# Kernel optimization log

Hardware: AMD Instinct MI355X
Metric: run time of the kernel (lower is better)

## Reference

```python
"""Hybrid bidirectional encoder trunk: DEPTH layers, each laid out as
  macaron half-step SwiGLU FFN -> parallel-branch token mixing (MLA + bidirectional GLA,
  merged by per-channel sigmoid gates, one output projection) -> macaron half-step SwiGLU FFN.
Every sub-layer uses sandwich RMSNorm: pre-norm on its input and post-norm on its output,
and the post-norm output is what gets added to the residual.
The same parameter arrays process two request groups:
  x_prompt (BATCH, SEQ, D_MODEL)          -> y_prompt (BATCH, SEQ, D_MODEL)
  x_sample (DEC_BATCH, DEC_SEQ, D_MODEL)  -> y_sample (DEC_BATCH, DEC_SEQ, D_MODEL)
"""
import jax, jax.numpy as jnp
from jax import lax
import numpy as np

D_MODEL = 1024
BATCH = 1
SEQ = 16384
DEPTH = 4
DEC_BATCH = 2
DEC_SEQ = 16384

MLA_HEADS = 8
NOPE_DIM = 64
ROPE_DIM = 32
QK_DIM = NOPE_DIM + ROPE_DIM
MLA_V_DIM = 64
Q_LORA = 256
KV_LORA = 128
MLA_WIDTH = MLA_HEADS * MLA_V_DIM
ROPE_THETA = 10000.0
Q_BLOCK = 128
GLA_HEADS = 4
GLA_KEY = D_MODEL // 2
GLA_VAL = D_MODEL
GLA_DK = GLA_KEY // GLA_HEADS
GLA_DV = GLA_VAL // GLA_HEADS
GATE_RANK = 16
GATE_NORM = 16.0
CHUNK = 64
D_FF = 2816
EPS = 1e-6
P_IN = Q_LORA + KV_LORA + ROPE_DIM + 2 * GLA_KEY + GLA_VAL + 2 * GATE_RANK + GLA_VAL + 2 * D_MODEL


def _rmsnorm(x, g):
    xf = x.astype(jnp.float32)
    y = xf * lax.rsqrt(jnp.mean(xf * xf, axis=-1, keepdims=True) + EPS)
    return (y * g.astype(jnp.float32)).astype(x.dtype)


def _swiglu(u, w_in, w_out):
    a, b = jnp.split(u @ w_in, 2, axis=-1)
    return (jax.nn.silu(a) * b) @ w_out


def _rope_tables(s):
    inv_freq = 1.0 / (ROPE_THETA ** (jnp.arange(0, ROPE_DIM, 2, dtype=jnp.float32) / ROPE_DIM))
    ang = jnp.arange(s, dtype=jnp.float32)[:, None] * inv_freq[None, :]
    return jnp.cos(ang)[:, None, :], jnp.sin(ang)[:, None, :]


def _rope(x, cos, sin):
    half = ROPE_DIM // 2
    c, s = cos.astype(x.dtype), sin.astype(x.dtype)
    x1, x2 = x[..., :half], x[..., half:]
    return jnp.concatenate([x1 * c - x2 * s, x2 * c + x1 * s], axis=-1)


def _mla(cq, ckv, kpe, q_norm_g, w_uq, kv_norm_g, w_ukv):
    b, s, _ = cq.shape
    cos, sin = _rope_tables(s)
    q = (_rmsnorm(cq, q_norm_g) @ w_uq).reshape(b, s, MLA_HEADS, QK_DIM)
    q = jnp.concatenate([q[..., :NOPE_DIM], _rope(q[..., NOPE_DIM:], cos, sin)], axis=-1)
    kv = (_rmsnorm(ckv, kv_norm_g) @ w_ukv).reshape(b, s, MLA_HEADS, NOPE_DIM + MLA_V_DIM)
    k_nope, v = kv[..., :NOPE_DIM], kv[..., NOPE_DIM:]
    k_pe = _rope(kpe[:, :, None, :], cos, sin)
    k = jnp.concatenate([k_nope, jnp.broadcast_to(k_pe, (b, s, MLA_HEADS, ROPE_DIM))], axis=-1)
    scale = QK_DIM ** -0.5
    nq = s // Q_BLOCK
    qb = q.reshape(b, nq, Q_BLOCK, MLA_HEADS, QK_DIM).transpose(1, 0, 2, 3, 4)

    def attend(q_blk):
        sc = jnp.einsum('bqhd,bkhd->bhqk', q_blk, k).astype(jnp.float32) * scale
        p = jax.nn.softmax(sc, axis=-1).astype(v.dtype)
        return jnp.einsum('bhqk,bkhd->bqhd', p, v)

    o = lax.map(attend, qb)
    return o.transpose(1, 0, 2, 3, 4).reshape(b, s, MLA_WIDTH)


def _gla_chunked(q, k, v, g):
    b, s, h, dk = q.shape
    dv = v.shape[-1]
    n = s // CHUNK
    to_c = lambda t: t.reshape(b, n, CHUNK, h, t.shape[-1]).transpose(0, 3, 1, 2, 4)
    q, k, v, g = to_c(q), to_c(k), to_c(v), to_c(g)
    cb = jnp.cumsum(g, axis=3)
    cb_last = cb[:, :, :, -1:, :]
    q_t = q * jnp.exp(cb)
    k_t = k * jnp.exp(-cb)
    k_s = k * jnp.exp(cb_last - cb)
    mask = jnp.tril(jnp.ones((CHUNK, CHUNK), dtype=bool))
    att = jnp.where(mask, jnp.einsum('bhncd,bhned->bhnce', q_t, k_t), 0.0)
    o_intra = jnp.einsum('bhnce,bhnev->bhncv', att, v)
    u = jnp.einsum('bhncd,bhncv->bhndv', k_s, v)
    decay = jnp.exp(cb_last[:, :, :, 0, :])

    def step(state, inp):
        d, uc = inp
        return d[..., None] * state + uc, state

    init = jnp.zeros((b, h, dk, dv), jnp.float32)
    _, s_prev = lax.scan(step, init, (jnp.moveaxis(decay, 2, 0), jnp.moveaxis(u, 2, 0)))
    s_prev = jnp.moveaxis(s_prev, 0, 2)
    o = o_intra + jnp.einsum('bhncd,bhndv->bhncv', q_t, s_prev)
    return o.transpose(0, 2, 3, 1, 4).reshape(b, s, h, dv)


def _gla(gq, gk, gv, ga, gog, wa2_f, ba_f, wa2_b, ba_b, norm_g):
    b, s, _ = gq.shape
    f32 = jnp.float32
    q = gq.reshape(b, s, GLA_HEADS, GLA_DK).astype(f32) * (GLA_DK ** -0.5)
    k = gk.reshape(b, s, GLA_HEADS, GLA_DK).astype(f32)
    v = gv.reshape(b, s, GLA_HEADS, GLA_DV).astype(f32)
    ga_f, ga_b = ga[..., :GATE_RANK], ga[..., GATE_RANK:]
    g_f = (jax.nn.log_sigmoid((ga_f @ wa2_f + ba_f).astype(f32)) / GATE_NORM).reshape(b, s, GLA_HEADS, GLA_DK)
    g_b = (jax.nn.log_sigmoid((ga_b @ wa2_b + ba_b).astype(f32)) / GATE_NORM).reshape(b, s, GLA_HEADS, GLA_DK)
    fl = lambda t: jnp.flip(t, axis=1)
    o = _gla_chunked(q, k, v, g_f) + fl(_gla_chunked(fl(q), fl(k), fl(v), fl(g_b)))
    o = _rmsnorm(o, norm_g)
    o = o * jax.nn.silu(gog.reshape(b, s, GLA_HEADS, GLA_DV).astype(f32))
    return o.reshape(b, s, GLA_VAL).astype(gq.dtype)


def _split_in(z):
    sizes = (Q_LORA, KV_LORA, ROPE_DIM, GLA_KEY, GLA_KEY, GLA_VAL, 2 * GATE_RANK, GLA_VAL, 2 * D_MODEL)
    idx = np.cumsum(sizes)[:-1].tolist()
    return jnp.split(z, idx, axis=-1)


def _trunk(x, ffn1_pre_g, ffn1_w_in, ffn1_w_out, ffn1_post_g, mix_pre_g, w_in,
           q_norm_g, w_uq, kv_norm_g, w_ukv, w_oa, gla_wa2_f, gla_ba_f, gla_wa2_b, gla_ba_b,
           gla_norm_g, w_ob, w_out, mix_post_g, ffn2_pre_g, ffn2_w_in, ffn2_w_out, ffn2_post_g):
    for l in range(DEPTH):
        x = x + 0.5 * _rmsnorm(_swiglu(_rmsnorm(x, ffn1_pre_g[l]), ffn1_w_in[l], ffn1_w_out[l]), ffn1_post_g[l])
        u = _rmsnorm(x, mix_pre_g[l])
        cq, ckv, kpe, gq, gk, gv, ga, gog, bg = _split_in(u @ w_in[l])
        o_a = _mla(cq, ckv, kpe, q_norm_g[l], w_uq[l], kv_norm_g[l], w_ukv[l]) @ w_oa[l]
        o_b = _gla(gq, gk, gv, ga, gog, gla_wa2_f[l], gla_ba_f[l], gla_wa2_b[l], gla_ba_b[l], gla_norm_g[l]) @ w_ob[l]
        gate = jax.nn.sigmoid(bg)
        merged = gate[..., :D_MODEL] * o_a + gate[..., D_MODEL:] * o_b
        x = x + _rmsnorm(merged @ w_out[l], mix_post_g[l])
        x = x + 0.5 * _rmsnorm(_swiglu(_rmsnorm(x, ffn2_pre_g[l]), ffn2_w_in[l], ffn2_w_out[l]), ffn2_post_g[l])
    return x


def setup_inputs(seed: int = 0) -> dict:
    key = jax.random.key(seed)
    ks = iter(jax.random.split(key, 32))
    nrm = lambda shape, fan_in: jax.random.normal(next(ks), shape, jnp.float32) * (fan_in ** -0.5)
    gain = lambda n: 1.0 + 0.05 * jax.random.normal(next(ks), (DEPTH, n), jnp.float32)
    bias = lambda n: 0.01 * jax.random.normal(next(ks), (DEPTH, n), jnp.float32)
    return {
        "x_prompt": jax.random.normal(next(ks), (BATCH, SEQ, D_MODEL), jnp.float32),
        "x_sample": jax.random.normal(next(ks), (DEC_BATCH, DEC_SEQ, D_MODEL), jnp.float32),
        "ffn1_pre_g": gain(D_MODEL),
        "ffn1_w_in": nrm((DEPTH, D_MODEL, 2 * D_FF), D_MODEL),
        "ffn1_w_out": nrm((DEPTH, D_FF, D_MODEL), D_FF),
        "ffn1_post_g": gain(D_MODEL),
        "mix_pre_g": gain(D_MODEL),
        "w_in": nrm((DEPTH, D_MODEL, P_IN), D_MODEL),
        "q_norm_g": gain(Q_LORA),
        "w_uq": nrm((DEPTH, Q_LORA, MLA_HEADS * QK_DIM), Q_LORA),
        "kv_norm_g": gain(KV_LORA),
        "w_ukv": nrm((DEPTH, KV_LORA, MLA_HEADS * (NOPE_DIM + MLA_V_DIM)), KV_LORA),
        "w_oa": nrm((DEPTH, MLA_WIDTH, D_MODEL), MLA_WIDTH),
        "gla_wa2_f": nrm((DEPTH, GATE_RANK, GLA_KEY), GATE_RANK),
        "gla_ba_f": bias(GLA_KEY),
        "gla_wa2_b": nrm((DEPTH, GATE_RANK, GLA_KEY), GATE_RANK),
        "gla_ba_b": bias(GLA_KEY),
        "gla_norm_g": gain(GLA_DV),
        "w_ob": nrm((DEPTH, GLA_VAL, D_MODEL), GLA_VAL),
        "w_out": nrm((DEPTH, D_MODEL, D_MODEL), D_MODEL),
        "mix_post_g": gain(D_MODEL),
        "ffn2_pre_g": gain(D_MODEL),
        "ffn2_w_in": nrm((DEPTH, D_MODEL, 2 * D_FF), D_MODEL),
        "ffn2_w_out": nrm((DEPTH, D_FF, D_MODEL), D_FF),
        "ffn2_post_g": gain(D_MODEL),
    }


def reference(x_prompt, x_sample, ffn1_pre_g, ffn1_w_in, ffn1_w_out, ffn1_post_g, mix_pre_g, w_in,
              q_norm_g, w_uq, kv_norm_g, w_ukv, w_oa, gla_wa2_f, gla_ba_f, gla_wa2_b, gla_ba_b,
              gla_norm_g, w_ob, w_out, mix_post_g, ffn2_pre_g, ffn2_w_in, ffn2_w_out, ffn2_post_g):
    y_prompt = _trunk(x_prompt, ffn1_pre_g, ffn1_w_in, ffn1_w_out, ffn1_post_g, mix_pre_g, w_in,
                      q_norm_g, w_uq, kv_norm_g, w_ukv, w_oa, gla_wa2_f, gla_ba_f, gla_wa2_b, gla_ba_b,
                      gla_norm_g, w_ob, w_out, mix_post_g, ffn2_pre_g, ffn2_w_in, ffn2_w_out, ffn2_post_g)
    y_sample = _trunk(x_sample, ffn1_pre_g, ffn1_w_in, ffn1_w_out, ffn1_post_g, mix_pre_g, w_in,
                      q_norm_g, w_uq, kv_norm_g, w_ukv, w_oa, gla_wa2_f, gla_ba_f, gla_wa2_b, gla_ba_b,
                      gla_norm_g, w_ob, w_out, mix_post_g, ffn2_pre_g, ffn2_w_in, ffn2_w_out, ffn2_post_g)
    return (y_prompt, y_sample)
```

## Files before the change

kernel.hip:

```cpp
#include <hip/hip_runtime.h>
#include <hip/hip_cooperative_groups.h>
#include <cstdio>
namespace cg = cooperative_groups;

typedef unsigned short u16;
typedef short bf16x8 __attribute__((ext_vector_type(8)));
typedef short s16x4 __attribute__((ext_vector_type(4)));
typedef float f32x16 __attribute__((ext_vector_type(16)));
typedef __bf16 bf2_t __attribute__((ext_vector_type(2)));
typedef float f2_t __attribute__((ext_vector_type(2)));
typedef unsigned u32x4 __attribute__((ext_vector_type(4)));
#define DI __device__ __forceinline__
#define MFMA(a, b, c) __builtin_amdgcn_mfma_f32_32x32x16_bf16((a), (b), (c), 0, 0, 0)

constexpr int SEQ = 16384;
constexpr int NSEQ = 3;
constexpr int MALL = SEQ * NSEQ;
constexpr int DM = 1024;
constexpr int DFF = 2816;
constexpr int NFF2 = 5632;
constexpr int PIN = 5568;
constexpr int ZLD = 5632;
constexpr int Z_CQ = 0, Z_CKV = 256, Z_KPE = 384, Z_GQ = 416, Z_GK = 928, Z_GV = 1440, Z_GA = 2464, Z_GOG = 2496, Z_BG = 3520;
constexpr float EPS = 1e-6f;
// ... 4 lines not shown
constexpr size_t W_IN = W_FFN1_OUT + (size_t)DM * DFF;
constexpr size_t W_UQ = W_IN + (size_t)ZLD * DM;
constexpr size_t W_KN = W_UQ + (size_t)768 * 256;
constexpr size_t W_V = W_KN + (size_t)512 * 128;
constexpr size_t W_OA = W_V + (size_t)512 * 128;
constexpr size_t W_OB = W_OA + (size_t)DM * 512;
constexpr size_t W_OUT = W_OB + (size_t)DM * DM;
constexpr size_t W_FFN2_IN = W_OUT + (size_t)DM * DM;
constexpr size_t W_FFN2_OUT = W_FFN2_IN + (size_t)NFF2 * DM;
constexpr size_t W_END = W_FFN2_OUT + (size_t)DM * DFF;

constexpr size_t al256(size_t x) { return (x + 255) & ~(size_t)255; }
constexpr size_t OFF_WB = 0;
constexpr size_t OFF_ROPE = al256(OFF_WB + W_END * 2);
constexpr size_t OFF_H = al256(OFF_ROPE + (size_t)SEQ * 32 * 4);
constexpr size_t OFF_Y = al256(OFF_H + (size_t)MALL * DM * 2);
constexpr size_t OFF_ACT = al256(OFF_Y + (size_t)MALL * DM * 2);
constexpr size_t OFF_Z = OFF_ACT;
constexpr size_t OFF_Q = al256(OFF_Z + (size_t)SEQ * ZLD * 2);
constexpr size_t OFF_KN = al256(OFF_Q + (size_t)SEQ * 768 * 2);
constexpr size_t OFF_VT = al256(OFF_KN + (size_t)SEQ * 512 * 2);
constexpr size_t OFF_KPE = al256(OFF_VT + (size_t)SEQ * 512 * 2);
constexpr size_t OFF_OA = al256(OFF_KPE + (size_t)SEQ * 32 * 2);
constexpr size_t OFF_MIXEND = al256(OFF_OA + (size_t)SEQ * 512 * 2);
constexpr size_t OFF_ACTEND = al256(OFF_ACT + (size_t)MALL * DFF * 2);
static_assert(OFF_MIXEND <= OFF_ACTEND, "mixer scratch must fit in act");
constexpr size_t OFF_ST = OFF_ACTEND;
constexpr size_t OFF_DEC = al256(OFF_ST + (size_t)NCHUNK * 4 * 2 * 256 * 128 * 2);
constexpr size_t OFF_GC = al256(OFF_DEC + (size_t)NCHUNK * 4 * 2 * 128 * 4);
constexpr size_t OFF_OG = al256(OFF_GC + (size_t)2 * SEQ * 512 * 4);
constexpr size_t OFF_MG = al256(OFF_OG + (size_t)SEQ * DM * 2);
constexpr size_t OFF_END = al256(OFF_MG + (size_t)SEQ * DM * 2);
constexpr size_t OFF_BAR = OFF_END;
static_assert(OFF_BAR + 16384 <= (size_t)768 * 1024 * 1024, "workspace overflow");

struct Params {
  const float* in[25];
  float* out;
  char* ws;
};

DI unsigned pk2(float a, float b) { f2_t v = {a, b}; return __builtin_bit_cast(unsigned, __builtin_convertvector(v, bf2_t)); }
DI u16 f2bf(float a) { return (u16)(pk2(a, 0.f) & 0xffffu); }
DI float bf2f(u16 v) { return __uint_as_float(((unsigned)v) << 16); }
DI float bflo(unsigned v) { return __uint_as_float(v << 16); }
DI float bfhi(unsigned v) { return __uint_as_float(v & 0xffff0000u); }
DI float wave_sum(float v) {
#pragma unroll
  for (int o = 32; o >= 1; o >>= 1) v += __shfl_xor(v, o);
  return v;
}
DI int opaque_tid() { int t = threadIdx.x; asm volatile("" : "+v"(t)); return t; }
DI const float* in_ptr(const Params& p, int k) { asm volatile("" : "+s"(k)); return p.in[k]; }
DI int crow(int i, int h) { return (i & 3) + 8 * (i >> 2) + 4 * h; }
DI float sigmoidf_(float x) { return 1.f / (1.f + __expf(-x)); }
DI float siluf_(float x) { return x / (1.f + __expf(-x)); }


#define XB_TMO      128
#define XB_XCNT(j)  (256  + 64 * (j))
#define XB_XSUB(j)  (1280 + 64 * (j))
#define XB_XGEN(j)  (2304 + 64 * (j))
#define XB_TOP      3328
#define XB_TOPGEN   3392
#define XCD_BAR_WORDS 3456
#define XB_SPIN_CAP (1u << 18)
#define LAS __attribute__((address_space(3)))

__device__ __forceinline__ unsigned xb_ld(unsigned* p)              { return __hip_atomic_load(p, __ATOMIC_RELAXED, __HIP_MEMORY_SCOPE_AGENT); }
__device__ __forceinline__ unsigned xb_add(unsigned* p, unsigned v) { return __hip_atomic_fetch_add(p, v, __ATOMIC_RELAXED, __HIP_MEMORY_SCOPE_AGENT); }
__device__ __forceinline__ unsigned xb_xcc_id() { return (unsigned)__builtin_amdgcn_s_getreg((3 << 11) | 20) & 0xFu; }
#define XB_SPIN(cond, bar) do { unsigned _sp = 0; while (cond) { __builtin_amdgcn_s_sleep(1); \
    if ((++_sp & 255u) == 0u) { if (xb_ld(&(bar)[XB_TMO])) break; if (_sp > XB_SPIN_CAP) { atomicAdd(&(bar)[XB_TMO], 1u); break; } } } } while (0)

struct XcdBarrier {
    unsigned* bar; unsigned x;
    volatile LAS unsigned* st;
};

__device__ __forceinline__ XcdBarrier xcd_barrier_post(unsigned* bar, volatile LAS unsigned* st) {
    XcdBarrier b; b.bar = bar; b.x = xb_xcc_id(); b.st = st;
    if (threadIdx.x == 0) (void)xb_add(&bar[XB_XCNT(b.x)], 1u);
    return b;
}
__device__ __forceinline__ void xcd_barrier_complete(unsigned* bar, unsigned x, unsigned& nloc, unsigned& nx) {
    const unsigned G = gridDim.x * gridDim.y * gridDim.z;
    unsigned sum, cnt, mine, sp = 0u;
    for (;;) {
        sum = 0u; cnt = 0u; mine = 0u;
#pragma unroll
        for (unsigned j = 0; j < 16; ++j) { const unsigned c = xb_ld(&bar[XB_XCNT(j)]); sum += c; cnt += (c > 0u) ? 1u : 0u; mine = (j == x) ? c : mine; }
        if (sum == G) break;
        __builtin_amdgcn_s_sleep(1);
        if ((++sp & 255u) == 0u) { if (xb_ld(&bar[XB_TMO])) break; if (sp > XB_SPIN_CAP) { atomicAdd(&bar[XB_TMO], 1u); break; } }
    }
    nloc = mine > 0u ? mine : 1u; nx = cnt > 0u ? cnt : 1u;
}

__device__ __forceinline__ void xcd_barrier(const XcdBarrier& b) {
    asm volatile("s_waitcnt vmcnt(0)" ::: "memory");
    __syncthreads();
    int tid0_ = threadIdx.x; asm volatile("" : "+v"(tid0_));
    if (tid0_ == 0) {
        unsigned* bar = b.bar; asm volatile("" : "+s"(bar));
        unsigned bx_ = b.x; asm volatile("" : "+s"(bx_));
        __builtin_amdgcn_s_waitcnt(0);
// ... 166 lines not shown
  for (int k = 0; k < NK; ++k) {
    const int row = k * RPI + rr;
    u32x4 v = *(const u32x4*)(reg + row * 144 + ch * 16);
    rowfn(row, ch * 8, v, pre[k]);
  }
}

DI void tile_coords(int id, int MT, int NT, int& tm, int& tn) {
  const int per = 32 * NT;
  const int sr = id / per, rem = id - sr * per;
  tn = rem >> 5;
  tm = sr * 32 + (rem & 31);
}

#define EPI_LOOP                                   \
  _Pragma("unroll") for (int mi = 0; mi < 4; ++mi) \
  _Pragma("unroll") for (int ni = 0; ni < 2; ++ni) \
  _Pragma("unroll") for (int i = (__builtin_amdgcn_sched_barrier(0), 0); i < 16; ++i)

constexpr int SMEM_BYTES = 74752;

__global__ void __launch_bounds__(256, 2) fwd_megakernel(Params p) {
  cg::grid_group grid = cg::this_grid();
  __shared__ __attribute__((aligned(16))) char smem_raw[SMEM_BYTES];
  u16* smem = (u16*)smem_raw;
  const int G = gridDim.x;
  int bid = blockIdx.x;
  __shared__ uint4 xb_words;
  if (threadIdx.x == 0) xb_words = make_uint4(0u, 0u, 0u, 0u);
  __syncthreads();
  XcdBarrier xb = xcd_barrier_post((unsigned*)(p.ws + OFF_BAR), (volatile LAS unsigned*)&xb_words);

  char* ws = p.ws;
#define Wb ((u16*)(ws + OFF_WB))
#define ropec ((float*)(ws + OFF_ROPE))
#define ropes (((float*)(ws + OFF_ROPE)) + SEQ * 16)
#define Hb ((u16*)(ws + OFF_H))
#define Yb ((u16*)(ws + OFF_Y))
#define ACT ((u16*)(ws + OFF_ACT))
#define Z ((u16*)(ws + OFF_Z))
#define Qb ((u16*)(ws + OFF_Q))
#define KN ((u16*)(ws + OFF_KN))
#define VT ((u16*)(ws + OFF_VT))
#define KPE ((u16*)(ws + OFF_KPE))
#define OA ((u16*)(ws + OFF_OA))
#define ST ((u16*)(ws + OFF_ST))
#define DEC ((float*)(ws + OFF_DEC))
#define GC ((float*)(ws + OFF_GC))
#define OG ((u16*)(ws + OFF_OG))
#define MG ((u16*)(ws + OFF_MG))
  float* X = p.out;

  auto convert_weights = [&](int l) __attribute__((always_inline)) {
    const int t = opaque_tid();
    const int lane = t & 63, w = t >> 6, r = lane & 31, h = lane >> 5;
    const int wm = w >> 1, wn = w & 1;
    (void)lane; (void)r; (void)h; (void)wm; (void)wn;
    float* tile = (float*)smem_raw;
    for (int mat = 0; mat < 11; ++mat) {
      const float* src; int K, N; size_t dst; int map; const float* ksc = nullptr;
      switch (mat) {
        case 0: src = in_ptr(p, 3) + (size_t)l * DM * NFF2; K = DM; N = NFF2; dst = W_FFN1_IN; map = 1; break;
        case 1: src = in_ptr(p, 4) + (size_t)l * DFF * DM; K = DFF; N = DM; dst = W_FFN1_OUT; map = 0; break;
        case 2: src = in_ptr(p, 7) + (size_t)l * DM * PIN; K = DM; N = PIN; dst = W_IN; map = 0; break;
        case 3: src = in_ptr(p, 9) + (size_t)l * 256 * 768; K = 256; N = 768; dst = W_UQ; map = 0; ksc = in_ptr(p, 8) + l * 256; break;
        case 4: src = in_ptr(p, 11) + (size_t)l * 128 * 1024; K = 128; N = 1024; dst = W_KN; map = 2; ksc = in_ptr(p, 10) + l * 128; break;
        case 5: src = in_ptr(p, 12) + (size_t)l * 512 * DM; K = 512; N = DM; dst = W_OA; map = 0; break;
        case 6: src = in_ptr(p, 18) + (size_t)l * DM * DM; K = DM; N = DM; dst = W_OB; map = 0; break;
        case 7: src = in_ptr(p, 19) + (size_t)l * DM * DM; K = DM; N = DM; dst = W_OUT; map = 0; break;
        case 8: src = in_ptr(p, 22) + (size_t)l * DM * NFF2; K = DM; N = NFF2; dst = W_FFN2_IN; map = 1; break;
        case 9: src = in_ptr(p, 23) + (size_t)l * DFF * DM; K = DFF; N = DM; dst = W_FFN2_OUT; map = 0; break;
        default: src = nullptr; K = DM; N = 64; dst = W_IN + (size_t)PIN * DM; map = 3; break;
      }
      const int kt_n = K / 64, nt_n = N / 64;
      for (int id = bid; id < kt_n * nt_n; id += G) {
        const int kt = id % kt_n, nt = id / kt_n;
        const int k0 = kt * 64, n0 = nt * 64;
        __syncthreads();
        if (map != 3) {
#pragma unroll
          for (int i = 0; i < 4; ++i) {
            const int kk = (t >> 4) + 16 * i, nn = (t & 15) * 4;
            float4 v = *(const float4*)(src + (size_t)(k0 + kk) * N + n0 + nn);
            float sc = ksc ? ksc[k0 + kk] : 1.f;
            tile[kk * 65 + nn + 0] = v.x * sc; tile[kk * 65 + nn + 1] = v.y * sc;
            tile[kk * 65 + nn + 2] = v.z * sc; tile[kk * 65 + nn + 3] = v.w * sc;
          }
        }
        __syncthreads();
        const int nl = t >> 2, kc = (t & 3) * 16;
        const int n = n0 + nl;
        size_t drow;
        if (map == 0) drow = dst + (size_t)n * K;
        else if (map == 1) { const int isb = n >= DFF; const int j = n - isb * DFF; drow = dst + (size_t)((j >> 5) * 64 + isb * 32 + (j & 31)) * K; }
        else if (map == 2) { const int hd = n >> 7, cc = n & 127; drow = (cc < 64) ? (W_KN + (size_t)(hd * 64 + cc) * K) : (W_V + (size_t)(hd * 64 + cc - 64) * K); }
        else drow = dst + (size_t)nl * K;
        unsigned o[8];
#pragma unroll
        for (int j = 0; j < 8; ++j) {
          float a = (map == 3) ? 0.f : tile[(kc + 2 * j) * 65 + nl];
          float b = (map == 3) ? 0.f : tile[(kc + 2 * j + 1) * 65 + nl];
          o[j] = pk2(a, b);
        }
        uint4* dp = (uint4*)(Wb + drow + k0 + kc);
        dp[0] = make_uint4(o[0], o[1], o[2], o[3]);
        dp[1] = make_uint4(o[4], o[5], o[6], o[7]);
      }
    }
  };

  auto rn_pass = [&](int mode, float coef, const float* post_g, const float* pre_g) __attribute__((always_inline)) {
    const int t = opaque_tid();
    const int lane = t & 63, w = t >> 6, r = lane & 31, h = lane >> 5;
    const int wm = w >> 1, wn = w & 1;
    (void)lane; (void)r; (void)h; (void)wm; (void)wn;
    typedef float f4v __attribute__((ext_vector_type(4)));
    typedef unsigned u2v __attribute__((ext_vector_type(2)));
    const int gw = bid * 4 + w, nw = G * 4;
    constexpr int RB = 4;
    f4v pg[4], qg[4];
#pragma unroll
    for (int i = 0; i < 4; ++i) {
      pg[i] = (mode == 1) ? *(const f4v*)(post_g + lane * 4 + 256 * i) : (f4v){0.f, 0.f, 0.f, 0.f};
      qg[i] = pre_g ? *(const f4v*)(pre_g + lane * 4 + 256 * i) : (f4v){0.f, 0.f, 0.f, 0.f};
    }
    for (int row0 = gw; row0 < MALL; row0 += RB * nw) {
      f4v xv[RB][4];
      u2v yu[RB][4];
#pragma unroll
      for (int j = 0; j < RB; ++j) {
        int row = row0 + j * nw;
        if (row >= MALL) row = row0;
        const float* xs;
        if (mode == 0) xs = (row < SEQ) ? (in_ptr(p, 0) + (size_t)row * DM) : (in_ptr(p, 1) + (size_t)(row - SEQ) * DM);
        else xs = X + (size_t)row * DM;
#pragma unroll
        for (int i = 0; i < 4; ++i) xv[j][i] = *(const f4v*)(xs + lane * 4 + 256 * i);
        if (mode == 1) {
#pragma unroll
          for (int i = 0; i < 4; ++i) yu[j][i] = *(const u2v*)(Yb + (size_t)row * DM + lane * 4 + 256 * i);
        }
      }
#pragma unroll
      for (int j = 0; j < RB; ++j) {
        const int row = row0 + j * nw;
        if (row < MALL) {
          if (mode == 1) {
            float yv[16];
            float ss = 0.f;
#pragma unroll
            for (int i = 0; i < 4; ++i) {
              yv[4 * i + 0] = bflo(yu[j][i][0]); yv[4 * i + 1] = bfhi(yu[j][i][0]);
              yv[4 * i + 2] = bflo(yu[j][i][1]); yv[4 * i + 3] = bfhi(yu[j][i][1]);
            }
#pragma unroll
            for (int i = 0; i < 16; ++i) ss += yv[i] * yv[i];
            ss = wave_sum(ss);
            const float ry = rsqrtf(ss * (1.f / DM) + EPS) * coef;
#pragma unroll
            for (int i = 0; i < 4; ++i)
#pragma unroll
              for (int k = 0; k < 4; ++k) xv[j][i][k] += yv[4 * i + k] * ry * pg[i][k];
          }
#pragma unroll
          for (int i = 0; i < 4; ++i) *(f4v*)(X + (size_t)row * DM + lane * 4 + 256 * i) = xv[j][i];
          if (pre_g) {
            float ss = 0.f;
#pragma unroll
            for (int i = 0; i < 4; ++i)
#pragma unroll
              for (int k = 0; k < 4; ++k) ss += xv[j][i][k] * xv[j][i][k];
            ss = wave_sum(ss);
            const float rx = rsqrtf(ss * (1.f / DM) + EPS);
#pragma unroll
            for (int i = 0; i < 4; ++i) {
              u2v o;
              o[0] = pk2(xv[j][i][0] * rx * qg[i][0], xv[j][i][1] * rx * qg[i][1]);
              o[1] = pk2(xv[j][i][2] * rx * qg[i][2], xv[j][i][3] * rx * qg[i][3]);
              *(u2v*)(Hb + (size_t)row * DM + lane * 4 + 256 * i) = o;
            }
          }
        }
      }
    }
  };

  auto ffn_in = [&](size_t woff) __attribute__((always_inline)) {
    const int t = opaque_tid();
    const int lane = t & 63, w = t >> 6, r = lane & 31, h = lane >> 5;
    const int wm = w >> 1, wn = w & 1;
    (void)lane; (void)r; (void)h; (void)wm; (void)wn;
    const int MT = MALL / 256, NT = NFF2 / 128;
    for (int id = bid; id < MT * NT; id += G) {
      int tm, tn; tile_coords(id, MT, NT, tm, tn);
      const int m0 = tm * 256, n0 = tn * 128;
      Acc c; acc_zero(c);
      gemm_kloop(Hb + (size_t)m0 * DM, DM, Wb + woff + (size_t)n0 * DM, DM, DM, smem, c);
#ifdef DUP_KLOOP
      acc_zero(c);
      gemm_kloop(Hb + (size_t)m0 * DM, DM, Wb + woff + (size_t)n0 * DM, DM, DM, smem, c);
#endif
      const int jb0 = ((n0 + wn * 64) >> 6) * 32;
      const unsigned obase = (unsigned)((m0 + wm * 128) * DFF + jb0);
      epi_store<1>(smem,
        [&](int mi, int ni, int i) { return siluf_(c.a[mi][0][i]) * c.a[mi][1][i]; },
        [&](int row, int col, u32x4 v) { *(u32x4*)(ACT + obase + (unsigned)(row * DFF + col)) = v; });
    }
  };
  auto gemm_plain = [&](const u16* A, int lda, int K, const u16* Bt, u16* C, int ldc, int M, int N) __attribute__((always_inline)) {
    const int t = opaque_tid();
    const int lane = t & 63, w = t >> 6, r = lane & 31, h = lane >> 5;
    const int wm = w >> 1, wn = w & 1;
    (void)lane; (void)r; (void)h; (void)wm; (void)wn;
    const int MT = M / 256, NT = N / 128;
    for (int id = bid; id < MT * NT; id += G) {
      int tm, tn; tile_coords(id, MT, NT, tm, tn);
      const int m0 = tm * 256, n0 = tn * 128;
      Acc c; acc_zero(c);
      gemm_kloop(A + (size_t)m0 * lda, lda, Bt + (size_t)n0 * K, K, K, smem, c);
      const unsigned obase = (unsigned)((m0 + wm * 128) * ldc + n0 + wn * 64);
      epi_store<2>(smem,
        [&](int mi, int ni, int i) { return c.a[mi][ni][i]; },
        [&](int row, int col, u32x4 v) { *(u32x4*)(C + obase + (unsigned)(row * ldc + col)) = v; });
    }
  };

  auto prep_phase = [&](int l) __attribute__((always_inline)) {
    int pb_ = bid; asm volatile("" : "+s"(pb_));
    const int t = opaque_tid();
    const int lane = t & 63, w = t >> 6, r = lane & 31, h = lane >> 5;
    const int wm = w >> 1, wn = w & 1;
    (void)lane; (void)r; (void)h; (void)wm; (void)wn;
    float* sc = (float*)(smem_raw + 2 * GEMM_LDS);
    const int NQ = 64 * 6, NK = 64 * 4, NV = 2 * 128, NPE = 64, NG1 = NCHUNK * 4;
    const float qscale = 0.10206207261596577f * 1.4426950408889634f;
    {
      for (int id = pb_; id < NG1; id += G) {
        const int t = opaque_tid();
        const int lane = t & 63, w = t >> 6, r = lane & 31, h = lane >> 5;
        const int wm = w >> 1, wn = w & 1;
        (void)lane; (void)r; (void)h; (void)wm; (void)wn;
        const int n = id >> 2, hd = id & 3;
        const int t0 = n * 64;
        u16* ksT = smem;
        u16* vT = smem + 2 * 128 * LROW;
        u16* sk = vT;
        float* sga = (float*)(smem_raw + 55296);
        __syncthreads();
        {
          const int cc = t >> 2, part = t & 3;
          const u16* kp = Z + (size_t)(t0 + cc) * ZLD + Z_GK + hd * 128 + part * 32;
#pragma unroll
          for (int j = 0; j < 4; ++j) *(u32x4*)(sk + cc * 128 + part * 32 + j * 8) = *(const u32x4*)(kp + j * 8);
          u32x4 gv = *(const u32x4*)(Z + (size_t)(t0 + cc) * ZLD + Z_GA + part * 8);
#pragma unroll
          for (int k = 0; k < 4; ++k) { sga[cc * 32 + part * 8 + 2 * k] = bflo(gv[k]); sga[cc * 32 + part * 8 + 2 * k + 1] = bfhi(gv[k]); }
        }
        __syncthreads();
        {
          const int dir = t >> 7, d = t & 127;
          const float* wa2 = (dir ? in_ptr(p, 15) : in_ptr(p, 13)) + (size_t)l * 16 * 512 + hd * 128 + d;
          const float ba = ((dir ? in_ptr(p, 16) : in_ptr(p, 14)) + (size_t)l * 512)[hd * 128 + d];
          float wcol[16];
#pragma unroll
          for (int rr = 0; rr < 16; ++rr) wcol[rr] = wa2[rr * 512];
          const float* gar = sga + dir * 16;
          float tot = 0.f;
          for (int cc = 0; cc < 64; ++cc) {
            float pre = ba;
#pragma unroll
            for (int rr = 0; rr < 16; ++rr) pre += gar[cc * 32 + rr] * wcol[rr];
            tot += (fminf(pre, 0.f) - __logf(1.f + __expf(-fabsf(pre)))) * (1.f / 16.f);
          }
          DEC[((size_t)(n * 4 + hd) * 2 + dir) * 128 + d] = __expf(tot);
          float* gc = GC + (size_t)dir * SEQ * 512 + (size_t)t0 * 512 + hd * 128 + d;
          float cb = 0.f;
          u16* krow_out = ksT + (dir * 128 + d) * LROW;
          for (int ci = 0; ci < 64; ++ci) {
            const int cc = dir ? (63 - ci) : ci;
            float pre = ba;
// ... 100 lines not shown
      }
      for (int q = (pb_ + G - ((NQ + NK) % G)) % G; q < NV; q += G) {
        const int t = opaque_tid();
        const int lane = t & 63, w = t >> 6, r = lane & 31, h = lane >> 5;
        const int wm = w >> 1, wn = w & 1;
        (void)lane; (void)r; (void)h; (void)wm; (void)wn;
        const int tm = q & 1, tn = q >> 1;
        const int m0 = tm * 256, n0 = tn * 128;
        __syncthreads();
        row_scales(Z + (size_t)n0 * ZLD + Z_CKV, ZLD, 128, sc, 128);
        Acc c; acc_zero(c);
        gemm_kloop(Wb + W_V + (size_t)m0 * 128, 128, Z + (size_t)n0 * ZLD + Z_CKV, ZLD, 128, smem, c);
        {
          const unsigned obase = (unsigned)((m0 + wm * 128) * SEQ + n0 + wn * 64);
          epi_store<2>(smem,
            [&](int mi, int ni, int i) { return c.a[mi][ni][i] * sc[wn * 64 + ni * 32 + r]; },
            [&](int row, int col, u32x4 v) { *(u32x4*)(VT + obase + (unsigned)(row * SEQ + col)) = v; });
        }
      }
      for (int q = (pb_ + G - ((NQ + NK + NV) % G)) % G; q < NPE; q += G) {
        const int t = opaque_tid();
        const int lane = t & 63, w = t >> 6, r = lane & 31, h = lane >> 5;
        const int wm = w >> 1, wn = w & 1;
        (void)lane; (void)r; (void)h; (void)wm; (void)wn;
        const int tok = q * 256 + t;
        const u16* src = Z + (size_t)tok * ZLD + Z_KPE;
        float v[32];
#pragma unroll
        for (int j = 0; j < 4; ++j) {
          uint4 u = *(const uint4*)(src + j * 8);
          unsigned uu[4] = {u.x, u.y, u.z, u.w};
#pragma unroll
          for (int k = 0; k < 4; ++k) { v[j * 8 + 2 * k] = bflo(uu[k]); v[j * 8 + 2 * k + 1] = bfhi(uu[k]); }
        }
        float o[32];
#pragma unroll
        for (int i = 0; i < 16; ++i) {
          const float cs = ropec[tok * 16 + i], sn = ropes[tok * 16 + i];
          o[i] = v[i] * cs - v[i + 16] * sn;
          o[i + 16] = v[i + 16] * cs + v[i] * sn;
        }
#pragma unroll
        for (int j = 0; j < 4; ++j) {
          uint4 u;
          u.x = pk2(o[j * 8 + 0], o[j * 8 + 1]); u.y = pk2(o[j * 8 + 2], o[j * 8 + 3]);
          u.z = pk2(o[j * 8 + 4], o[j * 8 + 5]); u.w = pk2(o[j * 8 + 6], o[j * 8 + 7]);
          *(uint4*)(KPE + (size_t)tok * 32 + j * 8) = u;
        }
      }
    }
  };

  auto attn_phase = [&](int mode) __attribute__((always_inline)) {
    const int t = opaque_tid();
    const int lane = t & 63, w = t >> 6, r = lane & 31, h = lane >> 5;
    const int wm = w >> 1, wn = w & 1;
    (void)lane; (void)r; (void)h; (void)wm; (void)wn;
    if (mode & 1) for (int id = bid; id < 512; id += G) {
      const int e = id * 256 + t;
      const int d2 = e & 63, v = (e >> 6) & 255, dir = (e >> 14) & 1, hd = e >> 15;
      float s0 = 0.f, s1 = 0.f;
      const size_t eoff = (size_t)v * 128 + 2 * d2;
      for (int i0 = 0; i0 < NCHUNK; i0 += 16) {
        unsigned uu[16];
        float2 dd[16];
#pragma unroll
        for (int j = 0; j < 16; ++j) {
          const int n = dir ? (NCHUNK - 1 - (i0 + j)) : (i0 + j);
          const size_t base = ((size_t)(n * 4 + hd) * 2 + dir);
          uu[j] = *(const unsigned*)(ST + base * 32768 + eoff);
          dd[j] = *(const float2*)(DEC + base * 128 + 2 * d2);
        }
#pragma unroll
        for (int j = 0; j < 16; ++j) {
          const int n = dir ? (NCHUNK - 1 - (i0 + j)) : (i0 + j);
          const size_t base = ((size_t)(n * 4 + hd) * 2 + dir);
          *(unsigned*)(ST + base * 32768 + eoff) = pk2(s0, s1);
          s0 = dd[j].x * s0 + bflo(uu[j]);
          s1 = dd[j].y * s1 + bfhi(uu[j]);
        }
      }
    }
    constexpr int KROW = 104;
    constexpr int VR = 68;
    constexpr int ABUF = 64 * KROW + 64 * VR;
    u16* sK = smem;
    u16* sV = smem + 64 * KROW;
    if (mode & 2) for (int id = bid; id < 8 * 64; id += G) {
      const int hd = id & 7, qb = id >> 3;
      const int q0 = qb * 256 + w * 64;
      bf16x8 bq[2][6];
#pragma unroll
      for (int qt = 0; qt < 2; ++qt)
#pragma unroll
        for (int ks = 0; ks < 6; ++ks) bq[qt][ks] = *(const bf16x8*)(Qb + (size_t)(q0 + qt * 32 + r) * 768 + hd * 96 + ks * 16 + h * 8);
      f32x16 O[2][2];
#pragma unroll
      for (int j = 0; j < 2; ++j)
#pragma unroll
        for (int qt = 0; qt < 2; ++qt)
#pragma unroll
          for (int k = 0; k < 16; ++k) O[j][qt][k] = 0.f;
      float m[2] = {0.f, 0.f}, lsum[2] = {0.f, 0.f};
      const int kr = t >> 2, kc = t & 3;
      const u16* knp = KN + (size_t)kr * 512 + hd * 64 + kc * 16;
      const u16* kpp = KPE + (size_t)kr * 32 + kc * 8;
// ... 82 lines not shown
            for (int kt = 0; kt < 2; ++kt)
#pragma unroll
              for (int k = 0; k < 16; ++k) S[kt][qt][k] -= delta;
          }
          float ps = 0.f;
#pragma unroll
          for (int kt = 0; kt < 2; ++kt)
#pragma unroll
            for (int k = 0; k < 16; ++k) { S[kt][qt][k] = __builtin_amdgcn_exp2f(S[kt][qt][k]); ps += S[kt][qt][k]; }
          lsum[qt] += ps;
#pragma unroll
          for (int s2 = 0; s2 < 4; ++s2) {
            const int kt = s2 >> 1, sx = s2 & 1;
            unsigned pw[4];
#pragma unroll
            for (int j = 0; j < 4; ++j) pw[j] = pk2(S[kt][qt][8 * sx + 2 * j], S[kt][qt][8 * sx + 2 * j + 1]);
            pf[qt][s2] = __builtin_bit_cast(bf16x8, make_uint4(pw[0], pw[1], pw[2], pw[3]));
          }
        }
#pragma unroll
        for (int s2 = 0; s2 < 4; ++s2) {
          const int kt = s2 >> 1, sx = s2 & 1;
#pragma unroll
          for (int dt = 0; dt < 2; ++dt) {
            const u16* vp = cV + (dt * 32 + r) * VR + kt * 32 + 16 * sx + 4 * h;
            uint2 lo = *(const uint2*)(vp);
            uint2 hi = *(const uint2*)(vp + 8);
            bf16x8 fv = __builtin_bit_cast(bf16x8, make_uint4(lo.x, lo.y, hi.x, hi.y));
            O[dt][0] = MFMA(fv, pf[0][s2], O[dt][0]);
            O[dt][1] = MFMA(fv, pf[1][s2], O[dt][1]);
          }
        }
        cur ^= 1;
        __syncthreads();
      }
#pragma unroll
      for (int qt = 0; qt < 2; ++qt) {
        const float lt = lsum[qt] + __shfl_xor(lsum[qt], 32);
        const float inv = 1.f / lt;
#pragma unroll
        for (int dt = 0; dt < 2; ++dt)
#pragma unroll
          for (int g4 = 0; g4 < 4; ++g4) {
            uint2 o;
            o.x = pk2(O[dt][qt][4 * g4 + 0] * inv, O[dt][qt][4 * g4 + 1] * inv);
            o.y = pk2(O[dt][qt][4 * g4 + 2] * inv, O[dt][qt][4 * g4 + 3] * inv);
            *(uint2*)(OA + (size_t)(q0 + qt * 32 + r) * 512 + hd * 64 + dt * 32 + 8 * g4 + 4 * h) = o;
          }
      }
    }
  };

  auto gla_out_phase = [&](int l) __attribute__((always_inline)) {
    const int t = opaque_tid();
    const int lane = t & 63, w = t >> 6, r = lane & 31, h = lane >> 5;
    const int wm = w >> 1, wn = w & 1;
    (void)lane; (void)r; (void)h; (void)wm; (void)wn;
    constexpr int QROW = 136;
    u16* sQ = smem;
    u16* sKt = smem + 64 * QROW;
    u16* sVT = smem + 2 * 64 * QROW;
    float* sred = (float*)(smem + 2 * 64 * QROW + 256 * LROW);
    u16* sO = smem;
    constexpr int OROW = 264;
    const float qs = 0.08838834764831845f;
    const int cs = w & 1, vh = w >> 1;
    for (int id = bid; id < NCHUNK * 4; id += G) {
      const int n = id >> 2, hd = id & 3;
      const int t0 = n * 64;
      __syncthreads();
      {
        const int cc = t & 63, part = t >> 6;
#pragma unroll
        for (int q = 0; q < 8; ++q) {
          const int cg8 = (part * 8 + q) * 8;
          uint4 v = *(const uint4*)(Z + (size_t)(t0 + cc) * ZLD + Z_GV + hd * 256 + cg8);
          unsigned u[4] = {v.x, v.y, v.z, v.w};
#pragma unroll
          for (int j = 0; j < 4; ++j) {
            sVT[(cg8 + 2 * j) * LROW + cc] = (u16)(u[j] & 0xffffu);
            sVT[(cg8 + 2 * j + 1) * LROW + cc] = (u16)(u[j] >> 16);
          }
        }
      }
      f32x16 acc[4];
#pragma unroll
      for (int j = 0; j < 4; ++j)
#pragma unroll
        for (int k = 0; k < 16; ++k) acc[j][k] = 0.f;
      for (int dir = 0; dir < 2; ++dir) {
        __syncthreads();
        {
          const int cc = t >> 2, dp = (t & 3) * 32;
          const u16* qp = Z + (size_t)(t0 + cc) * ZLD + Z_GQ + hd * 128 + dp;
          const u16* kp = Z + (size_t)(t0 + cc) * ZLD + Z_GK + hd * 128 + dp;
          const float* gp = GC + (size_t)dir * SEQ * 512 + (size_t)(t0 + cc) * 512 + hd * 128 + dp;
#pragma unroll
          for (int j = 0; j < 4; ++j) {
            uint4 qv = *(const uint4*)(qp + j * 8);
            uint4 kv = *(const uint4*)(kp + j * 8);
            float4 g0 = *(const float4*)(gp + j * 8);
            float4 g1 = *(const float4*)(gp + j * 8 + 4);
            const float gg[8] = {g0.x, g0.y, g0.z, g0.w, g1.x, g1.y, g1.z, g1.w};
            const unsigned qu[4] = {qv.x, qv.y, qv.z, qv.w};
            const unsigned ku[4] = {kv.x, kv.y, kv.z, kv.w};
            unsigned qo[4], ko[4];
// ... 60 lines not shown
          __builtin_amdgcn_sched_barrier(0);
#pragma unroll
          for (int ks = 0; ks < 4; ++ks) { bf16x8 fbq = *(const bf16x8*)(bqp + (kb * 4 + ks) * 16); acc[mt] = MFMA(fs[bb & 1][ks], fbq, acc[mt]); }
          __builtin_amdgcn_sched_barrier(0);
        }
      }
      float ss = 0.f;
#pragma unroll
      for (int mt = 0; mt < 4; ++mt)
#pragma unroll
        for (int k = 0; k < 16; ++k) ss += acc[mt][k] * acc[mt][k];
      ss += __shfl_xor(ss, 32);
      if (h == 0) sred[vh * 64 + cs * 32 + r] = ss;
      __syncthreads();
      const float rs = rsqrtf((sred[cs * 32 + r] + sred[64 + cs * 32 + r]) * (1.f / 256.f) + EPS);
#pragma unroll
      for (int mt = 0; mt < 4; ++mt)
#pragma unroll
        for (int g4 = 0; g4 < 4; ++g4) {
          uint2 o;
          o.x = pk2(acc[mt][4 * g4 + 0] * rs, acc[mt][4 * g4 + 1] * rs);
          o.y = pk2(acc[mt][4 * g4 + 2] * rs, acc[mt][4 * g4 + 3] * rs);
          *(uint2*)(sO + (cs * 32 + r) * OROW + vh * 128 + mt * 32 + 8 * g4 + 4 * h) = o;
        }
      __syncthreads();
      {
        const int t3 = opaque_tid();
        const int cc = t3 >> 2, vp0 = (t3 & 3) * 64;
        const float* ng = in_ptr(p, 17) + (size_t)l * 256;
        u32x4 gvp[8];
#pragma unroll
        for (int j = 0; j < 8; ++j) gvp[j] = *(const u32x4*)(Z + (size_t)(t0 + cc) * ZLD + Z_GOG + hd * 256 + vp0 + j * 8);
        __builtin_amdgcn_sched_barrier(0);
#pragma unroll
        for (int j = 0; j < 8; ++j) {
          const int v0 = vp0 + j * 8;
          uint4 ov = *(const uint4*)(sO + cc * OROW + v0);
          uint4 gv = make_uint4(gvp[j][0], gvp[j][1], gvp[j][2], gvp[j][3]);
          float4 n0 = *(const float4*)(ng + v0), n1 = *(const float4*)(ng + v0 + 4);
          const float nn[8] = {n0.x, n0.y, n0.z, n0.w, n1.x, n1.y, n1.z, n1.w};
          const unsigned ou[4] = {ov.x, ov.y, ov.z, ov.w};
          const unsigned gu[4] = {gv.x, gv.y, gv.z, gv.w};
          unsigned res[4];
#pragma unroll
          for (int k = 0; k < 4; ++k)
            res[k] = pk2(bflo(ou[k]) * nn[2 * k] * siluf_(bflo(gu[k])), bfhi(ou[k]) * nn[2 * k + 1] * siluf_(bfhi(gu[k])));
          *(uint4*)(OG + (size_t)(t0 + cc) * DM + hd * 256 + v0) = make_uint4(res[0], res[1], res[2], res[3]);
        }
      }
    }
  };

  auto merge_phase = [&]() __attribute__((always_inline)) {
    const int t = opaque_tid();
    const int lane = t & 63, w = t >> 6, r = lane & 31, h = lane >> 5;
    const int wm = w >> 1, wn = w & 1;
    (void)lane; (void)r; (void)h; (void)wm; (void)wn;
    const int MT = SEQ / 256, NT = DM / 128;
    for (int id = bid; id < MT * NT; id += G) {
      int tm, tn; tile_coords(id, MT, NT, tm, tn);
      const int m0 = tm * 256, n0 = tn * 128;
      Acc c; acc_zero(c);
      gemm_kloop(OA + (size_t)m0 * 512, 512, Wb + W_OA + (size_t)n0 * 512, 512, 512, smem, c);
      {
        const unsigned zbase = (unsigned)((m0 + wm * 128) * ZLD + Z_BG + n0 + wn * 64);
        const unsigned obase = (unsigned)((m0 + wm * 128) * DM + n0 + wn * 64);
        epi_store_pre<2, 1>(smem,
          [&](int mi, int ni, int i) { return c.a[mi][ni][i]; },
          [&](int row, int col, int q) { return *(const u32x4*)(Z + zbase + (unsigned)(row * ZLD + col)); },
          [&](int row, int col, u32x4 v, const u32x4* pre) {
            const u32x4 g = pre[0];
            u32x4 o;
#pragma unroll
            for (int k = 0; k < 4; ++k) o[k] = pk2(bflo(v[k]) * sigmoidf_(bflo(g[k])), bfhi(v[k]) * sigmoidf_(bfhi(g[k])));
            *(u32x4*)(MG + obase + (unsigned)(row * DM + col)) = o;
          });
      }
      acc_zero(c);
      gemm_kloop(OG + (size_t)m0 * DM, DM, Wb + W_OB + (size_t)n0 * DM, DM, DM, smem, c);
      {
        const int t2 = opaque_tid();
        const int wm2 = t2 >> 7, wn2 = (t2 >> 6) & 1;
        const unsigned zbase = (unsigned)((m0 + wm2 * 128) * ZLD + Z_BG + DM + n0 + wn2 * 64);
        const unsigned obase = (unsigned)((m0 + wm2 * 128) * DM + n0 + wn2 * 64);
        epi_store_pre<2, 2>(smem,
          [&](int mi, int ni, int i) { return c.a[mi][ni][i]; },
          [&](int row, int col, int q) {
            return q == 0 ? *(const u32x4*)(Z + zbase + (unsigned)(row * ZLD + col))
                          : *(const u32x4*)(MG + obase + (unsigned)(row * DM + col));
          },
          [&](int row, int col, u32x4 v, const u32x4* pre) {
            const u32x4 g = pre[0], pm = pre[1];
            u32x4 o;
#pragma unroll
            for (int k = 0; k < 4; ++k)
              o[k] = pk2(bflo(pm[k]) + bflo(v[k]) * sigmoidf_(bflo(g[k])), bfhi(pm[k]) + bfhi(v[k]) * sigmoidf_(bfhi(g[k])));
            *(u32x4*)(MG + obase + (unsigned)(row * DM + col)) = o;
          });
      }
    }
  };

  for (int i = bid * 256 + opaque_tid(); i < SEQ * 16; i += G * 256) {
    const int pos = i >> 4, j = i & 15;
    const float inv_freq = exp2f(-(float)j * 0.8304820237218406f);
    const float angf = (float)pos * inv_freq;
    double a = (double)angf;
    const double twopi = 6.283185307179586476925286766559;
    a -= twopi * rint(a / twopi);
    const float af = (float)a;
    ropec[i] = __cosf(af);
    ropes[i] = __sinf(af);
  }
  convert_weights(0);
  rn_pass(0, 0.f, nullptr, in_ptr(p, 2));
  grid.sync();

  for (int l = 0; l < 4; ++l) {
    asm volatile("" : "+s"(bid));
    ffn_in(W_FFN1_IN);
#ifdef DUP_FFNIN
    xcd_barrier(xb);
    ffn_in(W_FFN1_IN);
#endif
    xcd_barrier(xb);
    gemm_plain(ACT, DFF, DFF, Wb + W_FFN1_OUT, Yb, DM, MALL, DM);
    xcd_barrier(xb);
    rn_pass(1, 0.5f, in_ptr(p, 5) + l * DM, in_ptr(p, 6) + l * DM);
    xcd_barrier(xb);
    for (int s = 0; s < NSEQ; ++s) {
      asm volatile("" : "+s"(bid));
      gemm_plain(Hb + (size_t)s * SEQ * DM, DM, DM, Wb + W_IN, Z, ZLD, SEQ, ZLD);
      xcd_barrier(xb);
      prep_phase(l);
#ifdef DUP_PREP
      xcd_barrier(xb);
      prep_phase(l);
#endif
      xcd_barrier(xb);
      attn_phase(1);
      xcd_barrier(xb);
      int bpar_ = bid; asm volatile("" : "+s"(bpar_));
      if (bpar_ & 1) { attn_phase(2); gla_out_phase(l); }
      else { gla_out_phase(l); attn_phase(2); }
      xcd_barrier(xb);
      merge_phase();
      xcd_barrier(xb);
      gemm_plain(MG, DM, DM, Wb + W_OUT, Yb + (size_t)s * SEQ * DM, DM, SEQ, DM);
      xcd_barrier(xb);
    }
    rn_pass(1, 1.0f, in_ptr(p, 20) + l * DM, in_ptr(p, 21) + l * DM);
    xcd_barrier(xb);
    ffn_in(W_FFN2_IN);
    xcd_barrier(xb);
    gemm_plain(ACT, DFF, DFF, Wb + W_FFN2_OUT, Yb, DM, MALL, DM);
    xcd_barrier(xb);
    rn_pass(1, 0.5f, in_ptr(p, 24) + l * DM, (l < 3) ? (in_ptr(p, 2) + (l + 1) * DM) : nullptr);
    if (l < 3) convert_weights(l + 1);
    xcd_barrier(xb);
  }
}

extern "C" void kernel_launch(void* const* d_in, const int* in_sizes, int n_in, void* d_out,
                              int out_size, void* d_ws, size_t ws_size, hipStream_t stream) {
  static int grid_blocks = 0;
  if (!grid_blocks) {
    int dev = 0, cus = 0, per_cu = 0;
    (void)hipGetDevice(&dev);
    (void)hipDeviceGetAttribute(&cus, hipDeviceAttributeMultiprocessorCount, dev);
    (void)hipOccupancyMaxActiveBlocksPerMultiprocessor(&per_cu, fwd_megakernel, 256, 0);
    if (per_cu > 2) per_cu = 2;
    if (per_cu < 1) per_cu = 1;
    grid_blocks = cus * per_cu;
  }
  Params p{};
  for (int i = 0; i < 25; ++i) p.in[i] = (const float*)d_in[i];
  p.out = (float*)d_out;
  p.ws = (char*)d_ws;
  (void)hipMemsetAsync((char*)d_ws + OFF_BAR, 0, XCD_BAR_WORDS * 4, stream);
  void* args[] = {&p};
  hipError_t e = hipLaunchCooperativeKernel((void*)fwd_megakernel, dim3(grid_blocks), dim3(256), args, 0, stream);
  if (e != hipSuccess) fprintf(stderr, "cooperative launch failed: %s (grid %d)\n", hipGetErrorString(e), grid_blocks);
}
```

Baseline: 28.03 ms.

## Split residual RMSNorm passes by sequence and overlap them with W_IN GEMM

The post-FFN1 and post-mixer residual/RMSNorm passes, which previously ran over all rows, now run per sequence slice. Each slice's norm work is interleaved with the W_IN projection GEMM of the current sequence inside a single barrier interval, with blocks alternating order by parity. The aim is to fill idle time in the GEMM phase with memory-bound norm work and to drop standalone barrier phases. It also adds opaque workspace/output pointer helpers to limit register pressure. This relies on careful row-range dependencies between sequences, and an error there would produce wrong results.

Result: no change. 27.85 ms (-0.6%).

```diff
diff --git a/kernel.hip b/kernel.hip
--- a/kernel.hip
+++ b/kernel.hip
@@ -80,6 +80,8 @@
 }
 DI int opaque_tid() { int t = threadIdx.x; asm volatile("" : "+v"(t)); return t; }
 DI const float* in_ptr(const Params& p, int k) { asm volatile("" : "+s"(k)); return p.in[k]; }
+DI char* ws_ptr(const Params& p) { long z = 0; asm volatile("" : "+s"(z)); return p.ws + z; }
+DI float* out_ptr(const Params& p) { long z = 0; asm volatile("" : "+s"(z)); return p.out + z; }
 DI int crow(int i, int h) { return (i & 3) + 8 * (i >> 2) + 4 * h; }
 DI float sigmoidf_(float x) { return 1.f / (1.f + __expf(-x)); }
 DI float siluf_(float x) { return x / (1.f + __expf(-x)); }
@@ -352,6 +354,7 @@
   float* X = p.out;
 
   auto convert_weights = [&](int l) __attribute__((always_inline)) {
+    char* ws = ws_ptr(p);
     const int t = opaque_tid();
     const int lane = t & 63, w = t >> 6, r = lane & 31, h = lane >> 5;
     const int wm = w >> 1, wn = w & 1;
@@ -409,7 +412,9 @@
     }
   };
 
-  auto rn_pass = [&](int mode, float coef, const float* post_g, const float* pre_g) __attribute__((always_inline)) {
+  auto rn_pass = [&](int mode, float coef, const float* post_g, const float* pre_g, int r0, int r1) __attribute__((always_inline)) {
+    char* ws = ws_ptr(p);
+    float* X = out_ptr(p);
     const int t = opaque_tid();
     const int lane = t & 63, w = t >> 6, r = lane & 31, h = lane >> 5;
     const int wm = w >> 1, wn = w & 1;
@@ -424,13 +429,13 @@
       pg[i] = (mode == 1) ? *(const f4v*)(post_g + lane * 4 + 256 * i) : (f4v){0.f, 0.f, 0.f, 0.f};
       qg[i] = pre_g ? *(const f4v*)(pre_g + lane * 4 + 256 * i) : (f4v){0.f, 0.f, 0.f, 0.f};
     }
-    for (int row0 = gw; row0 < MALL; row0 += RB * nw) {
+    for (int row0 = r0 + gw; row0 < r1; row0 += RB * nw) {
       f4v xv[RB][4];
       u2v yu[RB][4];
 #pragma unroll
       for (int j = 0; j < RB; ++j) {
         int row = row0 + j * nw;
-        if (row >= MALL) row = row0;
+        if (row >= r1) row = row0;
         const float* xs;
         if (mode == 0) xs = (row < SEQ) ? (in_ptr(p, 0) + (size_t)row * DM) : (in_ptr(p, 1) + (size_t)(row - SEQ) * DM);
         else xs = X + (size_t)row * DM;
@@ -444,7 +449,7 @@
 #pragma unroll
       for (int j = 0; j < RB; ++j) {
         const int row = row0 + j * nw;
-        if (row < MALL) {
+        if (row < r1) {
           if (mode == 1) {
             float yv[16];
             float ss = 0.f;
@@ -486,6 +491,7 @@
   };
 
   auto ffn_in = [&](size_t woff) __attribute__((always_inline)) {
+    char* ws = ws_ptr(p);
     const int t = opaque_tid();
     const int lane = t & 63, w = t >> 6, r = lane & 31, h = lane >> 5;
     const int wm = w >> 1, wn = w & 1;
@@ -508,6 +514,7 @@
     }
   };
   auto gemm_plain = [&](const u16* A, int lda, int K, const u16* Bt, u16* C, int ldc, int M, int N) __attribute__((always_inline)) {
+    char* ws = ws_ptr(p);
     const int t = opaque_tid();
     const int lane = t & 63, w = t >> 6, r = lane & 31, h = lane >> 5;
     const int wm = w >> 1, wn = w & 1;
@@ -526,6 +533,7 @@
   };
 
   auto prep_phase = [&](int l) __attribute__((always_inline)) {
+    char* ws = ws_ptr(p);
     int pb_ = bid; asm volatile("" : "+s"(pb_));
     const int t = opaque_tid();
     const int lane = t & 63, w = t >> 6, r = lane & 31, h = lane >> 5;
@@ -732,6 +740,7 @@
   };
 
   auto attn_phase = [&](int mode) __attribute__((always_inline)) {
+    char* ws = ws_ptr(p);
     const int t = opaque_tid();
     const int lane = t & 63, w = t >> 6, r = lane & 31, h = lane >> 5;
     const int wm = w >> 1, wn = w & 1;
@@ -920,6 +929,7 @@
   };
 
   auto gla_out_phase = [&](int l) __attribute__((always_inline)) {
+    char* ws = ws_ptr(p);
     const int t = opaque_tid();
     const int lane = t & 63, w = t >> 6, r = lane & 31, h = lane >> 5;
     const int wm = w >> 1, wn = w & 1;
@@ -1086,6 +1096,7 @@
   };
 
   auto merge_phase = [&]() __attribute__((always_inline)) {
+    char* ws = ws_ptr(p);
     const int t = opaque_tid();
     const int lane = t & 63, w = t >> 6, r = lane & 31, h = lane >> 5;
     const int wm = w >> 1, wn = w & 1;
@@ -1147,11 +1158,12 @@
     ropes[i] = __sinf(af);
   }
   convert_weights(0);
-  rn_pass(0, 0.f, nullptr, in_ptr(p, 2));
+  rn_pass(0, 0.f, nullptr, in_ptr(p, 2), 0, MALL);
   grid.sync();
 
   for (int l = 0; l < 4; ++l) {
     asm volatile("" : "+s"(bid));
+    char* ws = ws_ptr(p);
     ffn_in(W_FFN1_IN);
 #ifdef DUP_FFNIN
     xcd_barrier(xb);
@@ -1160,11 +1172,23 @@
     xcd_barrier(xb);
     gemm_plain(ACT, DFF, DFF, Wb + W_FFN1_OUT, Yb, DM, MALL, DM);
     xcd_barrier(xb);
-    rn_pass(1, 0.5f, in_ptr(p, 5) + l * DM, in_ptr(p, 6) + l * DM);
+    rn_pass(1, 0.5f, in_ptr(p, 5) + l * DM, in_ptr(p, 6) + l * DM, 0, SEQ);
     xcd_barrier(xb);
     for (int s = 0; s < NSEQ; ++s) {
       asm volatile("" : "+s"(bid));
-      gemm_plain(Hb + (size_t)s * SEQ * DM, DM, DM, Wb + W_IN, Z, ZLD, SEQ, ZLD);
+      char* ws = ws_ptr(p);
+      {
+        const float coefx = (s == 0) ? 0.5f : 1.0f;
+        const float* postx = ((s == 0) ? in_ptr(p, 5) : in_ptr(p, 20)) + l * DM;
+        const float* prex = ((s == 0) ? in_ptr(p, 6) : in_ptr(p, 21)) + l * DM;
+        const int r0x = (s == 0) ? SEQ : (s - 1) * SEQ, r1x = (s == 0) ? 3 * SEQ : s * SEQ;
+        int bq_ = bid; asm volatile("" : "+s"(bq_));
+        for (int step_ = 0; step_ < 2; ++step_) {
+          int sel_ = (step_ ^ bq_) & 1; asm volatile("" : "+s"(sel_));
+          if (sel_) rn_pass(1, coefx, postx, prex, r0x, r1x);
+          else gemm_plain(Hb + (size_t)s * SEQ * DM, DM, DM, Wb + W_IN, Z, ZLD, SEQ, ZLD);
+        }
+      }
       xcd_barrier(xb);
       prep_phase(l);
 #ifdef DUP_PREP
@@ -1183,13 +1207,13 @@
       gemm_plain(MG, DM, DM, Wb + W_OUT, Yb + (size_t)s * SEQ * DM, DM, SEQ, DM);
       xcd_barrier(xb);
     }
-    rn_pass(1, 1.0f, in_ptr(p, 20) + l * DM, in_ptr(p, 21) + l * DM);
+    rn_pass(1, 1.0f, in_ptr(p, 20) + l * DM, in_ptr(p, 21) + l * DM, 2 * SEQ, 3 * SEQ);
     xcd_barrier(xb);
     ffn_in(W_FFN2_IN);
     xcd_barrier(xb);
     gemm_plain(ACT, DFF, DFF, Wb + W_FFN2_OUT, Yb, DM, MALL, DM);
     xcd_barrier(xb);
-    rn_pass(1, 0.5f, in_ptr(p, 24) + l * DM, (l < 3) ? (in_ptr(p, 2) + (l + 1) * DM) : nullptr);
+    rn_pass(1, 0.5f, in_ptr(p, 24) + l * DM, (l < 3) ? (in_ptr(p, 2) + (l + 1) * DM) : nullptr, 0, MALL);
     if (l < 3) convert_weights(l + 1);
     xcd_barrier(xb);
   }
```
